# Kernel optimization log

Hardware: AMD Instinct MI355X
Metric: run time of the kernel (lower is better)

The kernel has to match this reference:

```python
"""Hybrid bidirectional encoder trunk (1 layer) applied to two request groups with shared weights.

Inputs:  x_prompt (BATCH, SEQ, D_MODEL), x_sample (DEC_BATCH, DEC_SEQ, D_MODEL), plus weights.
Outputs: (y_prompt (BATCH, SEQ, D_MODEL), y_sample (DEC_BATCH, DEC_SEQ, D_MODEL)).

Per layer: RMSNorm -> one combined input projection whose columns feed
  branch A: bidirectional S5 diagonal complex state-space layer (associative scan) + GLU to D_MODEL,
  branch B: bidirectional HGRN2 gated linear recurrence with state expansion (chunkwise) + per-head RMSNorm,
            swish output gate, projection to D_MODEL,
  per-channel sigmoid gates (from the same projection) merge the two branches, one output projection,
  residual add; RMSNorm -> PEER product-key single-neuron expert retrieval -> residual add.
Final RMSNorm. 16 learned meta tokens are prepended and dropped from the outputs.
"""
import math
import jax, jax.numpy as jnp
from jax import lax
import numpy as np

D_MODEL = 1024
BATCH = 1
SEQ = 16384
DEPTH = 1
DEC_BATCH = 2
DEC_SEQ = 16384

N_META = 16
EPS = 1e-6
S5_WIDTH = D_MODEL // 2
S5_GROUP = 16
S5_GROUPS = S5_WIDTH // S5_GROUP
S5_STATE = 64
S5_DT_MIN = 0.001
S5_DT_MAX = 0.1
HG_WIDTH = D_MODEL // 2
HG_HEAD_DIM = 128
HG_HEADS = HG_WIDTH // HG_HEAD_DIM
HG_CHUNK = 64
HG_PAD = HG_CHUNK - N_META
PEER_HEADS = 8
PEER_KEYS = 128
PEER_EXPERTS = PEER_KEYS * PEER_KEYS
PEER_QDIM = 256
PEER_HALF = PEER_QDIM // 2
PEER_TOPK = 16
PEER_BLOCK = 256
IN_SIZES = (S5_WIDTH, HG_WIDTH, HG_WIDTH, HG_WIDTH, HG_WIDTH, HG_WIDTH, D_MODEL, D_MODEL)
IN_COLS = S5_WIDTH + 5 * HG_WIDTH + 2 * D_MODEL


def rmsnorm(x, g):
    xf = x.astype(jnp.float32)
    y = xf * lax.rsqrt(jnp.mean(xf * xf, axis=-1, keepdims=True) + EPS) * g.astype(jnp.float32)
    return y.astype(x.dtype)


def _s5_combine(e1, e2):
    a1, b1 = e1
    a2, b2 = e2
    return a1 * a2, a2 * b1 + b2


def s5_mixer(u, lam_re, lam_im, log_step, b_re, b_im, c_re, c_im, d_skip):
    bsz, t, _ = u.shape
    f32 = jnp.float32
    uf = u.astype(f32).reshape(bsz, t, S5_GROUPS, S5_GROUP)
    bu = lax.complex(jnp.einsum('gnc,btgc->btgn', b_re.astype(f32), uf),
                     jnp.einsum('gnc,btgc->btgn', b_im.astype(f32), uf))
    state = None
    for direction in (0, 1):
        lam = lax.complex(lam_re[direction].astype(f32), lam_im[direction].astype(f32))
        step = jnp.exp(log_step[direction].astype(f32))[:, None]
        lam_bar = jnp.exp(lam * step)
        x_in = bu * ((lam_bar - 1.0) / lam)
        a = jnp.broadcast_to(lam_bar, x_in.shape)
        _, xs = lax.associative_scan(_s5_combine, (a, x_in), axis=1, reverse=(direction == 1))
        state = xs if state is None else state + xs
    c_mat = lax.complex(c_re.astype(f32), c_im.astype(f32))
    y = jnp.real(jnp.einsum('gcn,btgn->btgc', c_mat, state)).reshape(bsz, t, S5_WIDTH)
    y = y + d_skip.astype(f32) * u.astype(f32)
    return y.astype(u.dtype)


def hgrn2_chunked(q, log_f, k, v):
    bsz, t, h, dk = q.shape
    dv = v.shape[-1]
    n = t // HG_CHUNK

    def to_chunks(z):
        return z.reshape(bsz, n, HG_CHUNK, h, z.shape[-1]).transpose(1, 0, 3, 2, 4)

    qc, gc, kc, vc = to_chunks(q), to_chunks(log_f), to_chunks(k), to_chunks(v)
    b = jnp.cumsum(gc, axis=3)
    b_last = b[:, :, :, -1:, :]
    q_dec = qc * jnp.exp(b)
    k_inv = kc * jnp.exp(-b)
    k_end = kc * jnp.exp(b_last - b)
    mask = jnp.tril(jnp.ones((HG_CHUNK, HG_CHUNK), dtype=bool))
    scores = jnp.where(mask, jnp.einsum('nbhtd,nbhsd->nbhts', q_dec, k_inv), 0.0)
    o_intra = jnp.einsum('nbhts,nbhsv->nbhtv', scores, vc)
    chunk_kv = jnp.einsum('nbhsd,nbhsv->nbhdv', k_end, vc)
    decay = jnp.exp(b_last[:, :, :, 0, :])

    def step(s_prev, xs):
        q_d, dec, kv = xs
        o = jnp.einsum('bhtd,bhdv->bhtv', q_d, s_prev)
        return dec[..., None] * s_prev + kv, o

    s0 = jnp.zeros((bsz, h, dk, dv), jnp.float32)
    _, o_inter = lax.scan(step, s0, (q_dec, decay, chunk_kv))
    o = o_intra + o_inter
    return o.transpose(1, 0, 3, 2, 4).reshape(bsz, t, h, dv)


def hgrn2_mixer(q_pre, f_fwd, f_bwd, i_in, lb, norm_g):
    bsz, t, _ = q_pre.shape

    def heads(z):
        return z.astype(jnp.float32).reshape(bsz, t, HG_HEADS, HG_HEAD_DIM)

    def pad(z):
        return jnp.pad(z, ((0, 0), (HG_PAD, 0), (0, 0), (0, 0)))

    def flip(z):
        return jnp.flip(z, axis=1)

    q = pad(jax.nn.silu(heads(q_pre)))
    v = pad(heads(i_in))
    lbh = lb.astype(jnp.float32).reshape(HG_HEADS, HG_HEAD_DIM)
    o = None
    for direction, f_pre in enumerate((f_fwd, f_bwd)):
        g = lbh + (1.0 - lbh) * jax.nn.sigmoid(heads(f_pre))
        log_f = pad(jnp.log(g))
        k = pad(1.0 - g)
        if direction == 0:
            od = hgrn2_chunked(q, log_f, k, v)
        else:
            od = flip(hgrn2_chunked(flip(q), flip(log_f), flip(k), flip(v)))
        o = od if o is None else o + od
    o = o[:, HG_PAD:]
    o = o * lax.rsqrt(jnp.mean(o * o, axis=-1, keepdims=True) + EPS)
    return o.reshape(bsz, t, HG_WIDTH) * norm_g.astype(jnp.float32)


def peer(h, w_q, keys, u_tab, v_tab):
    bsz, t, d = h.shape
    flat = h.reshape(-1, d)
    n = flat.shape[0]
    nblk = -(-n // PEER_BLOCK)
    flat = jnp.pad(flat, ((0, nblk * PEER_BLOCK - n), (0, 0))).reshape(nblk, PEER_BLOCK, d)

    def block(hb):
        q = (hb @ w_q).reshape(PEER_BLOCK, PEER_HEADS, 2, PEER_HALF)
        s = jnp.einsum('nhpd,hpkd->nhpk', q, keys).astype(jnp.float32)
        s_top, i_top = lax.top_k(s, PEER_TOPK)
        cand = s_top[:, :, 0, :, None] + s_top[:, :, 1, None, :]
        c_top, c_idx = lax.top_k(cand.reshape(PEER_BLOCK, PEER_HEADS, PEER_TOPK * PEER_TOPK), PEER_TOPK)
        i1 = jnp.take_along_axis(i_top[:, :, 0], c_idx // PEER_TOPK, axis=-1)
        i2 = jnp.take_along_axis(i_top[:, :, 1], c_idx % PEER_TOPK, axis=-1)
        expert = i1 * PEER_KEYS + i2
        gate = jax.nn.softmax(c_top, axis=-1)
        act = jax.nn.gelu(jnp.einsum('nd,nhkd->nhk', hb, u_tab[expert]).astype(jnp.float32), approximate=False)
        return jnp.einsum('nhk,nhkd->nd', (gate * act).astype(hb.dtype), v_tab[expert])

    out = lax.map(block, flat).reshape(-1, d)[:n]
    return out.reshape(bsz, t, d)


def encoder(x, meta, norm1_g, w_in, s5_lam_re, s5_lam_im, s5_log_step, s5_b_re, s5_b_im,
            s5_c_re, s5_c_im, s5_d, w_glu, hg_lb, hg_norm_g, w_hg_out, w_out, norm2_g,
            peer_wq, peer_keys, peer_u, peer_v, final_g):
    bsz = x.shape[0]
    meta_b = jnp.broadcast_to(meta.astype(x.dtype)[None], (bsz, N_META, D_MODEL))
    hs = jnp.concatenate([meta_b, x], axis=1)
    lbs = jnp.cumsum(jax.nn.softmax(hg_lb.astype(jnp.float32), axis=0), axis=0)
    split_at = [int(c) for c in np.cumsum(IN_SIZES)[:-1]]
    for l in range(DEPTH):
        h = rmsnorm(hs, norm1_g[l])
        z = h @ w_in[l]
        u_s5, q_pre, f_fwd, f_bwd, i_in, o_gate, gate_a, gate_b = jnp.split(z, split_at, axis=-1)
        y_s5 = s5_mixer(u_s5, s5_lam_re[l], s5_lam_im[l], s5_log_step[l], s5_b_re[l], s5_b_im[l],
                        s5_c_re[l], s5_c_im[l], s5_d[l])
        ga, gb = jnp.split(jax.nn.gelu(y_s5, approximate=False) @ w_glu[l], 2, axis=-1)
        y_a = ga * jax.nn.sigmoid(gb)
        y_hg = hgrn2_mixer(q_pre, f_fwd, f_bwd, i_in, lbs[l], hg_norm_g[l]) * jax.nn.silu(o_gate.astype(jnp.float32))
        y_b = y_hg.astype(hs.dtype) @ w_hg_out[l]
        mixed = jax.nn.sigmoid(gate_a) * y_a + jax.nn.sigmoid(gate_b) * y_b
        hs = hs + mixed @ w_out[l]
        hs = hs + peer(rmsnorm(hs, norm2_g[l]), peer_wq[l], peer_keys[l], peer_u[l], peer_v[l])
    return rmsnorm(hs, final_g)[:, N_META:]


def setup_inputs(seed: int = 0) -> dict:
    key = jax.random.key(seed)
    ks = jax.random.split(key, 26)
    f32 = jnp.float32

    def nrm(k, shape, s):
        return jax.random.normal(k, shape, f32) * s

    lam_shape = (DEPTH, 2, S5_GROUPS, S5_STATE)
    n_idx = jnp.arange(S5_STATE, dtype=f32)
    log_lo, log_hi = math.log(S5_DT_MIN), math.log(S5_DT_MAX)
    return {
        "x_prompt": nrm(ks[0], (BATCH, SEQ, D_MODEL), 1.0),
        "x_sample": nrm(ks[1], (DEC_BATCH, DEC_SEQ, D_MODEL), 1.0),
        "meta": nrm(ks[2], (N_META, D_MODEL), 1.0),
        "norm1_g": 1.0 + nrm(ks[3], (DEPTH, D_MODEL), 0.01),
        "w_in": nrm(ks[4], (DEPTH, D_MODEL, IN_COLS), D_MODEL ** -0.5),
        "s5_lam_re": -0.5 + nrm(ks[5], lam_shape, 0.01),
        "s5_lam_im": math.pi * n_idx + nrm(ks[6], lam_shape, 0.01),
        "s5_log_step": log_lo + jax.random.uniform(ks[7], (DEPTH, 2, S5_GROUPS), f32) * (log_hi - log_lo),
        "s5_b_re": nrm(ks[8], (DEPTH, S5_GROUPS, S5_STATE, S5_GROUP), (2 * S5_GROUP) ** -0.5),
        "s5_b_im": nrm(ks[9], (DEPTH, S5_GROUPS, S5_STATE, S5_GROUP), (2 * S5_GROUP) ** -0.5),
        "s5_c_re": nrm(ks[10], (DEPTH, S5_GROUPS, S5_GROUP, S5_STATE), S5_STATE ** -0.5),
        "s5_c_im": nrm(ks[11], (DEPTH, S5_GROUPS, S5_GROUP, S5_STATE), S5_STATE ** -0.5),
        "s5_d": nrm(ks[12], (DEPTH, S5_WIDTH), 1.0),
        "w_glu": nrm(ks[13], (DEPTH, S5_WIDTH, 2 * D_MODEL), S5_WIDTH ** -0.5),
        "hg_lb": nrm(ks[14], (DEPTH + 1, HG_WIDTH), 0.1),
        "hg_norm_g": 1.0 + nrm(ks[15], (DEPTH, HG_WIDTH), 0.01),
        "w_hg_out": nrm(ks[16], (DEPTH, HG_WIDTH, D_MODEL), HG_WIDTH ** -0.5),
        "w_out": nrm(ks[17], (DEPTH, D_MODEL, D_MODEL), D_MODEL ** -0.5),
        "norm2_g": 1.0 + nrm(ks[18], (DEPTH, D_MODEL), 0.01),
        "peer_wq": nrm(ks[19], (DEPTH, D_MODEL, PEER_HEADS * PEER_QDIM), D_MODEL ** -0.5),
        "peer_keys": nrm(ks[20], (DEPTH, PEER_HEADS, 2, PEER_KEYS, PEER_HALF), PEER_HALF ** -0.5),
        "peer_u": nrm(ks[21], (DEPTH, PEER_EXPERTS, D_MODEL), D_MODEL ** -0.5),
        "peer_v": nrm(ks[22], (DEPTH, PEER_EXPERTS, D_MODEL), 0.2),
        "final_g": 1.0 + nrm(ks[23], (D_MODEL,), 0.01),
    }


def reference(x_prompt, x_sample, meta, norm1_g, w_in, s5_lam_re, s5_lam_im, s5_log_step, s5_b_re,
              s5_b_im, s5_c_re, s5_c_im, s5_d, w_glu, hg_lb, hg_norm_g, w_hg_out, w_out, norm2_g,
              peer_wq, peer_keys, peer_u, peer_v, final_g):
    y_prompt = encoder(x_prompt, meta, norm1_g, w_in, s5_lam_re, s5_lam_im, s5_log_step, s5_b_re,
                       s5_b_im, s5_c_re, s5_c_im, s5_d, w_glu, hg_lb, hg_norm_g, w_hg_out, w_out,
                       norm2_g, peer_wq, peer_keys, peer_u, peer_v, final_g)
    y_sample = encoder(x_sample, meta, norm1_g, w_in, s5_lam_re, s5_lam_im, s5_log_step, s5_b_re,
                       s5_b_im, s5_c_re, s5_c_im, s5_d, w_glu, hg_lb, hg_norm_g, w_hg_out, w_out,
                       norm2_g, peer_wq, peer_keys, peer_u, peer_v, final_g)
    return (y_prompt, y_sample)
```

## Files before the change

### kernel.hip

```cpp
#include <hip/hip_runtime.h>
#include <hip/hip_cooperative_groups.h>
#include <cstdio>
#include <cstdint>
#include <cmath>
namespace cg = cooperative_groups;

typedef unsigned short u16;
typedef __attribute__((ext_vector_type(8))) short bf16x8;
typedef __attribute__((ext_vector_type(16))) float f32x16;

#define MFMA32(a, b, c) __builtin_amdgcn_mfma_f32_32x32x16_bf16((a), (b), (c), 0, 0, 0)
#define ROWMAP(r, lane) (((r) & 3) + 8 * ((r) >> 2) + 4 * ((lane) >> 5))

constexpr int TP = 16448;
constexpr int NP = 3 * TP;
constexpr int NCH = 257;
constexpr int NCHT = 771;
constexpr int NR = 49152;
constexpr int ZLD = 2560;
constexpr int NTHR = 512;
constexpr int VSM = 64512;
constexpr int SMEM_BYTES = 2 * 256 * 136 * 2;

constexpr size_t OFF_WIN = 0;
constexpr size_t OFF_WGLU = OFF_WIN + 5120ull * 1024 * 2;
constexpr size_t OFF_WHG = OFF_WGLU + 2048ull * 512 * 2;
constexpr size_t OFF_WOUT = OFF_WHG + 1024ull * 512 * 2;
constexpr size_t OFF_WQ = OFF_WOUT + 1024ull * 1024 * 2;
constexpr size_t OFF_KEYS = OFF_WQ + 2048ull * 1024 * 2;
constexpr size_t OFF_H = OFF_KEYS + 16ull * 128 * 128 * 2;
constexpr size_t OFF_ZA = OFF_H + (size_t)NP * 1024 * 2;
constexpr size_t OFF_KV = OFF_ZA + (size_t)NP * 2560 * 2;
constexpr size_t OFF_DEC = OFF_KV + 8ull * 257 * 16384 * 2;
constexpr size_t OFF_YHG = OFF_DEC + 8ull * 257 * 128 * 4;
constexpr size_t OFF_CNT = OFF_YHG + (size_t)NP * 512 * 2;
constexpr size_t WS_TOTAL = OFF_CNT + 256;
constexpr size_t O2_PW = 0;
constexpr size_t O2_COEF = O2_PW + 32ull * 2 * 65 * 64 * 8;
constexpr size_t O2_KTAB = O2_COEF + 32ull * 2 * 64 * 8;
constexpr size_t O2_MCAT = O2_KTAB + 32ull * 2 * 64 * 256 * 4;
constexpr size_t O2_QM = O2_MCAT + 32ull * 1024 * 1280 * 2;
constexpr size_t O2_E = O2_QM + 32ull * 256 * 1024 * 2;
constexpr size_t O2_CARRY = O2_E + 32ull * 771 * 256 * 4;
constexpr size_t O2_YS5 = O2_CARRY + 32ull * 771 * 256 * 2;
constexpr size_t O2_TOTAL = O2_YS5 + (size_t)NP * 512 * 2;
static_assert(WS_TOTAL <= 536870912ull, "ws too big");
static_assert(O2_TOTAL <= 201326592ull, "out scratch too big");

struct Params {
  const float* in[24];
  float* out;
  char* ws;
};


__device__ __forceinline__ int tid_() { int v = threadIdx.x; asm volatile("" : "+v"(v)); return v; }
__device__ __forceinline__ int bid_() { int v = blockIdx.x; asm volatile("" : "+s"(v)); return v; }
#define IDX_DECL const int tidx_ = tid_(); const int bidx_ = bid_(); (void)tidx_; (void)bidx_;
typedef __attribute__((ext_vector_type(2))) __bf16 bf16v2_t;
typedef __attribute__((ext_vector_type(2))) float f32v2_t;
__device__ __forceinline__ u16 f2bf(float f) { return __builtin_bit_cast(u16, (__bf16)f); }
__device__ __forceinline__ float bf2f(u16 h) { return __uint_as_float(((unsigned)h) << 16); }
__device__ __forceinline__ unsigned pack2(float a, float b) { f32v2_t v = {a, b}; return __builtin_bit_cast(unsigned, __builtin_convertvector(v, bf16v2_t)); }
__device__ __forceinline__ float lo2f(unsigned u) { return __uint_as_float(u << 16); }
__device__ __forceinline__ float hi2f(unsigned u) { return __uint_as_float(u & 0xFFFF0000u); }
__device__ __forceinline__ float sigm(float x) { return __builtin_amdgcn_rcpf(1.f + __expf(-x)); }
__device__ __forceinline__ float silu(float x) { return x * __builtin_amdgcn_rcpf(1.f + __expf(-x)); }
__device__ __forceinline__ float gelu(float x) { return 0.5f * x * (1.f + erff(x * 0.70710678118654752f)); }
__device__ __forceinline__ const float* xrow(const Params& p, int r) {
  return (r < 16384) ? (p.in[0] + (size_t)r * 1024) : (p.in[1] + (size_t)(r - 16384) * 1024);
}
__device__ __forceinline__ float wsum(float v) {
  v += __shfl_xor(v, 1); v += __shfl_xor(v, 2); v += __shfl_xor(v, 4);
  v += __shfl_xor(v, 8); v += __shfl_xor(v, 16); v += __shfl_xor(v, 32);
  return v;
}
__device__ __forceinline__ void ins16(float (&a)[16], float v) {
#pragma unroll
  for (int j = 0; j < 16; j++) { float hi = fmaxf(a[j], v); v = fminf(a[j], v); a[j] = hi; }
}
__device__ __forceinline__ uint4 zero4() { return make_uint4(0u, 0u, 0u, 0u); }


__device__ __forceinline__ bool xcd_tile(int it, int MT, int NT, int& mt, int& nt) {
  IDX_DECL
  constexpr int MH = 4;
  const int x = bidx_ & 7, lb = bidx_ >> 3, nb = gridDim.x >> 3;
  const int L = lb + it * nb;
  const int per = NT * MH;
  const int jr = L / per, q = L - jr * per;
  const int r = x + 8 * jr;
  mt = r * MH + (q % MH); nt = q / MH;
  return r * MH < MT;
}

template <class LA, class LB>
__device__ __forceinline__ void gemm_main(f32x16 (&acc)[2][2], const int K, LA la, LB lb, char* smem, const int tid) {
  u16* sA = (u16*)smem;
  u16* sB = sA + 128 * 72;
  const int lane = tid & 63, w = tid >> 6, wm = w >> 1, wn = w & 1;
#pragma unroll
  for (int i = 0; i < 2; i++)
#pragma unroll
    for (int j = 0; j < 2; j++)
#pragma unroll
      for (int r = 0; r < 16; r++) acc[i][j][r] = 0.f;
  uint4 ra[4], rb[4];
#pragma unroll
  for (int i = 0; i < 4; i++) {
    const int id = tid + 256 * i;
    ra[i] = la(id >> 3, (id & 7) * 8);
    rb[i] = lb(id >> 3, (id & 7) * 8);
  }
  for (int k0 = 0; k0 < K; k0 += 64) {
    __syncthreads();
#pragma unroll
    for (int i = 0; i < 4; i++) {
      const int id = tid + 256 * i;
      const int r = id >> 3, kc = (id & 7) * 8;
      *(uint4*)&sA[r * 72 + kc] = ra[i];
      *(uint4*)&sB[r * 72 + kc] = rb[i];
    }
    __syncthreads();
    if (k0 + 64 < K) {
#pragma unroll
      for (int i = 0; i < 4; i++) {
        const int id = tid + 256 * i;
        ra[i] = la(id >> 3, k0 + 64 + (id & 7) * 8);
        rb[i] = lb(id >> 3, k0 + 64 + (id & 7) * 8);
      }
    }
#pragma unroll
    for (int kk = 0; kk < 4; kk++) {
      const int ko = kk * 16 + 8 * (lane >> 5);
      const bf16x8 a0 = *(const bf16x8*)&sA[(64 * wm + (lane & 31)) * 72 + ko];
      const bf16x8 a1 = *(const bf16x8*)&sA[(64 * wm + 32 + (lane & 31)) * 72 + ko];
      const bf16x8 b0 = *(const bf16x8*)&sB[(64 * wn + (lane & 31)) * 72 + ko];
      const bf16x8 b1 = *(const bf16x8*)&sB[(64 * wn + 32 + (lane & 31)) * 72 + ko];
      acc[0][0] = MFMA32(a0, b0, acc[0][0]);
      acc[0][1] = MFMA32(a0, b1, acc[0][1]);
      acc[1][0] = MFMA32(a1, b0, acc[1][0]);
      acc[1][1] = MFMA32(a1, b1, acc[1][1]);
    }
  }
}


typedef __attribute__((ext_vector_type(4))) float f32x4;
__device__ __forceinline__ int lds_byte(int r, int c) {
  const int st = (r >> 4) * 2 + (c >> 5), ob = (r & 15) * 64 + (c & 31) * 2;
  return st * 1024 + (ob ^ (((ob >> 9) & 1) << 5));
}
__device__ __forceinline__ void stage_rc(int b, int& R, int& C) {
  const int st = b >> 10, sb = b & 1023, swz = sb ^ (((sb >> 9) & 1) << 5);
  R = (st >> 1) * 16 + (swz >> 6);
  C = (st & 1) * 32 + ((swz & 63) >> 1);
}
#define WAIT_V0() asm volatile("s_waitcnt vmcnt(0)" ::: "memory")
template <class PA, class PB>
__device__ __forceinline__ void gemm512(f32x4 (&acc)[8][4], const int K, PA pa, PB pb, char* smem, const int tid) {
  constexpr int TILE_B = 256 * 64 * 2, STAGE_B = 2 * TILE_B;
  const int wid = tid >> 6, lane = tid & 63, wr = wid >> 2, wc = wid & 3, fr = lane & 15, fq = lane >> 4;
  int sR[4], sC[4];
#pragma unroll
  for (int i = 0; i < 4; i++) stage_rc(wid * 1024 + i * 8192 + lane * 16, sR[i], sC[i]);
#pragma unroll
  for (int m = 0; m < 8; m++)
#pragma unroll
    for (int n = 0; n < 4; n++) { acc[m][n][0] = 0.f; acc[m][n][1] = 0.f; acc[m][n][2] = 0.f; acc[m][n][3] = 0.f; }
#define GLDS_STAGE(buf, kt)                                                                                   \
  _Pragma("unroll") for (int i = 0; i < 4; i++) {                                                             \
    __builtin_amdgcn_global_load_lds((const unsigned*)pa(sR[i], (kt) * 64 + sC[i]),                           \
                                     (unsigned*)(smem + (buf) * STAGE_B + wid * 1024 + i * 8192), 16, 0, 0);  \
    __builtin_amdgcn_global_load_lds((const unsigned*)pb(sR[i], (kt) * 64 + sC[i]),                           \
                                     (unsigned*)(smem + (buf) * STAGE_B + TILE_B + wid * 1024 + i * 8192), 16, 0, 0); \
  }
  __syncthreads();
  GLDS_STAGE(0, 0)
  WAIT_V0();
  __syncthreads();
  const int nt = K >> 6;
  for (int t = 0; t < nt; t++) {
    const int cur = t & 1;
    if (t + 1 < nt) { GLDS_STAGE(cur ^ 1, t + 1) }
    const char* sa = smem + cur * STAGE_B;
    const char* sb = sa + TILE_B;
#pragma unroll
    for (int ks = 0; ks < 2; ks++) {
      bf16x8 At[8], Bf[4];
// ... 681 lines not shown
    __syncthreads();
    const int vcol = h * 128 + 32 * w + (lane & 31);
    const float gn = ng[vcol];
#pragma unroll
    for (int i = 0; i < 2; i++)
#pragma unroll
      for (int r = 0; r < 16; r++) {
        const int tt = 32 * i + ROWMAP(r, lane);
        const float ms = (part[tt] + part[64 + tt] + part[128 + tt] + part[192 + tt]) * (1.f / 128.f);
        YHG[(row0 + tt) * 512 + vcol] = f2bf(o[i][r] * rsqrtf(ms + 1e-6f) * gn);
      }
  }
}

__device__ __forceinline__ void ph_g2(const Params& p, char* smem) {
  IDX_DECL
  const u16* A = (const u16*)((char*)p.out + O2_YS5);
  const u16* W = (const u16*)(p.ws + OFF_WGLU);
  const u16* ZB = (const u16*)(p.ws + OFF_ZA);
  u16* MIX = (u16*)(p.ws + OFF_H);
  const int tid = tidx_;
  u16* Ct = (u16*)smem;
  for (int tile = bidx_; tile < (NR / 256) * 8; tile += gridDim.x) {
    const int mt = tile >> 3, nt = tile & 7;
    const int m0 = prow(mt * 256), n0 = nt * 256;
    f32x4 acc[8][4];
    const u16* Ab = A + (size_t)m0 * 512;
    const u16* Bb = W + (size_t)n0 * 512;
    auto pa = [&](int r, int k) -> const u16* { return Ab + (r * 512 + k); };
    auto pb = [&](int r, int k) -> const u16* { return Bb + (r * 512 + k); };
    gemm512(acc, 512, pa, pb, smem, tid);
    EPI_DECL
    STAGE512(Ct, v_)
    __syncthreads();
    const int cb = n0 >> 1;
#pragma unroll 2
    for (int q = 0; q < 8; q++) {
      const int id = te + 512 * q, row = id >> 4, oc = (id & 15) * 8;
      const size_t gm = (size_t)(m0 + row);
      const u16* cp = &Ct[row * 264 + (oc >> 4) * 32 + (oc & 15)];
      const uint4 ga = *(const uint4*)cp, gb = *(const uint4*)(cp + 16);
      const uint4 sg = *(const uint4*)(ZB + gm * 2048 + cb + oc);
      uint4 o;
      o.x = pack2(lo2f(sg.x) * lo2f(ga.x) * sigm(lo2f(gb.x)), hi2f(sg.x) * hi2f(ga.x) * sigm(hi2f(gb.x)));
      o.y = pack2(lo2f(sg.y) * lo2f(ga.y) * sigm(lo2f(gb.y)), hi2f(sg.y) * hi2f(ga.y) * sigm(hi2f(gb.y)));
      o.z = pack2(lo2f(sg.z) * lo2f(ga.z) * sigm(lo2f(gb.z)), hi2f(sg.z) * hi2f(ga.z) * sigm(hi2f(gb.z)));
      o.w = pack2(lo2f(sg.w) * lo2f(ga.w) * sigm(lo2f(gb.w)), hi2f(sg.w) * hi2f(ga.w) * sigm(hi2f(gb.w)));
      *(uint4*)(MIX + gm * 1024 + cb + oc) = o;
    }
  }
}

__device__ __forceinline__ void ph_g3(const Params& p, char* smem) {
  IDX_DECL
  const u16* A = (const u16*)(p.ws + OFF_YHG);
  const u16* W = (const u16*)(p.ws + OFF_WHG);
  const u16* ZB = (const u16*)(p.ws + OFF_ZA);
  u16* MIX = (u16*)(p.ws + OFF_H);
  const int tid = tidx_;
  u16* Ct = (u16*)smem;
  for (int tile = bidx_; tile < (NR / 256) * 4; tile += gridDim.x) {
    const int mt = tile >> 2, nt = tile & 3;
    const int m0 = prow(mt * 256), n0 = nt * 256;
    f32x4 acc[8][4];
    const u16* Ab = A + (size_t)m0 * 512;
    const u16* Bb = W + (size_t)n0 * 512;
    auto pa = [&](int r, int k) -> const u16* { return Ab + (r * 512 + k); };
    auto pb = [&](int r, int k) -> const u16* { return Bb + (r * 512 + k); };
    gemm512(acc, 512, pa, pb, smem, tid);
    EPI_DECL
    STAGE512(Ct, v_)
    __syncthreads();
#pragma unroll 2
    for (int q = 0; q < 16; q++) {
      const int id = te + 512 * q, row = id >> 5, c8 = (id & 31) * 8;
      const size_t gm = (size_t)(m0 + row);
      const int col = n0 + c8;
      uint4* dst = (uint4*)(MIX + gm * 1024 + col);
      *dst = fma8v(*dst, *(const uint4*)(ZB + gm * 2048 + 1024 + col), *(const uint4*)&Ct[row * 264 + c8]);
    }
  }
}

__device__ __forceinline__ void ph_g23(const Params& p, char* smem) {
  IDX_DECL
  const u16* A5 = (const u16*)((char*)p.out + O2_YS5);
  const u16* AH = (const u16*)(p.ws + OFF_YHG);
  const u16* WG = (const u16*)(p.ws + OFF_WGLU);
  const u16* WH = (const u16*)(p.ws + OFF_WHG);
  const u16* ZB = (const u16*)(p.ws + OFF_ZA);
  u16* MIX = (u16*)(p.ws + OFF_H);
  const int tid = tidx_;
  u16* Ct = (u16*)smem;
  for (int tile = bidx_; tile < (NR / 256) * 4; tile += gridDim.x) {
    const int mt = tile >> 2, nt = tile & 3;
    const int m0 = prow(mt * 256), n0 = nt * 256;
    f32x4 acc[8][4];
    {
      const u16* Ab = AH + (size_t)m0 * 512;
      const u16* Bb = WH + (size_t)n0 * 512;
      auto pa = [&](int r, int k) -> const u16* { return Ab + (r * 512 + k); };
      auto pb = [&](int r, int k) -> const u16* { return Bb + (r * 512 + k); };
      gemm512(acc, 512, pa, pb, smem, tid);
    }
    EPI_DECL
    STAGE512(Ct, v_)
    __syncthreads();
#pragma unroll 1
    for (int half = 0; half < 2; half++) {
#pragma unroll 2
      for (int q = 0; q < 8; q++) {
        const int id = te + 512 * q, row = id >> 4, oc = (id & 15) * 8;
        const size_t gm = (size_t)(m0 + row);
        const int col = n0 + half * 128 + oc;
        *(uint4*)(MIX + gm * 1024 + col) = mul8(*(const uint4*)(ZB + gm * 2048 + 1024 + col), *(const uint4*)&Ct[row * 264 + half * 128 + oc]);
      }
    }
#pragma unroll 1
    for (int half = 0; half < 2; half++) {
      {
        const u16* Ab = A5 + (size_t)m0 * 512;
        const u16* Bb = WG + (size_t)(2 * n0 + half * 256) * 512;
        auto pa = [&](int r, int k) -> const u16* { return Ab + (r * 512 + k); };
        auto pb = [&](int r, int k) -> const u16* { return Bb + (r * 512 + k); };
        gemm512(acc, 512, pa, pb, smem, tid);
      }
      STAGE512(Ct, v_)
      __syncthreads();
#pragma unroll 2
      for (int q = 0; q < 8; q++) {
        const int id = te + 512 * q, row = id >> 4, oc = (id & 15) * 8;
        const size_t gm = (size_t)(m0 + row);
        const int col = n0 + half * 128 + oc;
        const u16* cp = &Ct[row * 264 + (oc >> 4) * 32 + (oc & 15)];
        const uint4 ga = *(const uint4*)cp, gb = *(const uint4*)(cp + 16);
        const uint4 sg = *(const uint4*)(ZB + gm * 2048 + col);
        uint4* dst = (uint4*)(MIX + gm * 1024 + col);
        const uint4 mo = *dst;
        uint4 o;
        o.x = pack2(lo2f(mo.x) + lo2f(sg.x) * lo2f(ga.x) * sigm(lo2f(gb.x)), hi2f(mo.x) + hi2f(sg.x) * hi2f(ga.x) * sigm(hi2f(gb.x)));
        o.y = pack2(lo2f(mo.y) + lo2f(sg.y) * lo2f(ga.y) * sigm(lo2f(gb.y)), hi2f(mo.y) + hi2f(sg.y) * hi2f(ga.y) * sigm(hi2f(gb.y)));
        o.z = pack2(lo2f(mo.z) + lo2f(sg.z) * lo2f(ga.z) * sigm(lo2f(gb.z)), hi2f(mo.z) + hi2f(sg.z) * hi2f(ga.z) * sigm(hi2f(gb.z)));
        o.w = pack2(lo2f(mo.w) + lo2f(sg.w) * lo2f(ga.w) * sigm(lo2f(gb.w)), hi2f(mo.w) + hi2f(sg.w) * hi2f(ga.w) * sigm(hi2f(gb.w)));
        *dst = o;
      }
    }
  }
}

__device__ __forceinline__ void ph_g4(const Params& p, char* smem) {
  IDX_DECL
  const u16* A = (const u16*)(p.ws + OFF_H);
  const u16* W = (const u16*)(p.ws + OFF_WOUT);
  const int tid = tidx_;
  u16* Ct = (u16*)smem;
  for (int tile = bidx_; tile < (NR / 256) * 4; tile += gridDim.x) {
    const int mt = tile >> 2, nt = tile & 3;
    const int r0 = mt * 256, m0 = prow(r0), n0 = nt * 256;
    f32x4 acc[8][4];
    const u16* Ab = A + (size_t)m0 * 1024;
    const u16* Bb = W + (size_t)n0 * 1024;
    auto pa = [&](int r, int k) -> const u16* { return Ab + (r * 1024 + k); };
    auto pb = [&](int r, int k) -> const u16* { return Bb + (r * 1024 + k); };
    gemm512(acc, 1024, pa, pb, smem, tid);
    EPI_DECL
    STAGE512(Ct, v_)
    __syncthreads();
    const float* xb = xrow(p, r0);
#pragma unroll 4
    for (int q = 0; q < 16; q++) {
      const int id = te + 512 * q, row = id >> 5, c8 = (id & 31) * 8;
      const uint4 c = *(const uint4*)&Ct[row * 264 + c8];
      const float4 xa = *(const float4*)(xb + (size_t)row * 1024 + n0 + c8);
      const float4 xc = *(const float4*)(xb + (size_t)row * 1024 + n0 + c8 + 4);
      float* o = p.out + (size_t)(r0 + row) * 1024 + n0 + c8;
      *(float4*)o = make_float4(xa.x + lo2f(c.x), xa.y + hi2f(c.x), xa.z + lo2f(c.y), xa.w + hi2f(c.y));
      *(float4*)(o + 4) = make_float4(xc.x + lo2f(c.z), xc.y + hi2f(c.z), xc.z + lo2f(c.w), xc.w + hi2f(c.w));
    }
  }
}

__device__ __forceinline__ void ph_norm2(const Params& p) {
  IDX_DECL
  const int lane = tidx_ & 63;
  const int gw = (bidx_ * NTHR + tidx_) >> 6, nw = gridDim.x * (NTHR / 64);
  u16* H2 = (u16*)(p.ws + OFF_ZA);
  const float* g = p.in[18];
  const float4 g0 = ((const float4*)g)[2 * lane], g1 = ((const float4*)g)[2 * lane + 1];
  const float4 g2 = ((const float4*)g)[128 + 2 * lane], g3 = ((const float4*)g)[128 + 2 * lane + 1];
  for (int P = gw; P < NR; P += nw) {
    uint4* dst = (uint4*)(H2 + (size_t)P * 1024);
    const float* src = p.out + (size_t)P * 1024;
    const float4 v0 = ((const float4*)src)[2 * lane], v1 = ((const float4*)src)[2 * lane + 1];
    const float4 v2 = ((const float4*)src)[128 + 2 * lane], v3 = ((const float4*)src)[128 + 2 * lane + 1];
    float ss = v0.x * v0.x + v0.y * v0.y + v0.z * v0.z + v0.w * v0.w + v1.x * v1.x + v1.y * v1.y + v1.z * v1.z + v1.w * v1.w +
               v2.x * v2.x + v2.y * v2.y + v2.z * v2.z + v2.w * v2.w + v3.x * v3.x + v3.y * v3.y + v3.z * v3.z + v3.w * v3.w;
    ss = wsum(ss);
    const float rs = rsqrtf(ss * (1.f / 1024.f) + 1e-6f);
    uint4 o0, o1;
    o0.x = pack2(v0.x * rs * g0.x, v0.y * rs * g0.y); o0.y = pack2(v0.z * rs * g0.z, v0.w * rs * g0.w);
    o0.z = pack2(v1.x * rs * g1.x, v1.y * rs * g1.y); o0.w = pack2(v1.z * rs * g1.z, v1.w * rs * g1.w);
    o1.x = pack2(v2.x * rs * g2.x, v2.y * rs * g2.y); o1.y = pack2(v2.z * rs * g2.z, v2.w * rs * g2.w);
    o1.z = pack2(v3.x * rs * g3.x, v3.y * rs * g3.y); o1.w = pack2(v3.z * rs * g3.z, v3.w * rs * g3.w);
    dst[lane] = o0; dst[64 + lane] = o1;
  }
}


__device__ __forceinline__ void sort32_desc(float (&a)[32]) {
#pragma unroll
  for (int ks = 1; ks <= 5; ks++) {
#pragma unroll
    for (int js = ks - 1; js >= 0; js--) {
#pragma unroll
      for (int i = 0; i < 32; i++) {
        const int k = 1 << ks, j = 1 << js, l = i ^ j;
        if (l > i) {
          const bool desc = ((i & k) == 0);
          const float hi = fmaxf(a[i], a[l]), lo = fminf(a[i], a[l]);
          a[i] = desc ? hi : lo; a[l] = desc ? lo : hi;
        }
      }
    }
  }
}
__device__ __forceinline__ void merge16_desc(float (&t)[16], const float (&b)[16]) {
#pragma unroll
  for (int i = 0; i < 16; i++) t[i] = fmaxf(t[i], b[15 - i]);
#pragma unroll
  for (int js = 3; js >= 0; js--) {
#pragma unroll
    for (int i = 0; i < 16; i++) {
      const int j = 1 << js, l = i ^ j;
      if (l > i) { const float hi = fmaxf(t[i], t[l]), lo = fminf(t[i], t[l]); t[i] = hi; t[l] = lo; }
    }
  }
}

__device__ __forceinline__ void ph_peer_q(const Params& p, char* smem) {
  IDX_DECL
  const u16* H2 = (const u16*)(p.ws + OFF_ZA);
  const u16* W = (const u16*)(p.ws + OFF_WQ);
  const u16* KY = (const u16*)(p.ws + OFF_KEYS);
  float* TK = (float*)(p.ws + OFF_YHG);
  u16* Ct = (u16*)smem;
  float* Sc = (float*)smem;
  const int tid = tidx_;
  for (int tile = bidx_; tile < 192 * 8; tile += gridDim.x) {
    const int ch = tile / (192 * 4), rem = tile - ch * (192 * 4);
    const int mt = rem >> 2, h = ch * 4 + (rem & 3);
    const int m0 = mt * 256, n0 = h * 256;
    f32x4 acc[8][4];
    const u16* Ab = H2 + (size_t)m0 * 1024;
    const u16* Bb = W + (size_t)n0 * 1024;
    auto pa = [&](int r, int k) -> const u16* { return Ab + (r * 1024 + k); };
    auto pb = [&](int r, int k) -> const u16* { return Bb + (r * 1024 + k); };
    gemm512(acc, 1024, pa, pb, smem, tid);
    EPI_DECL
#pragma unroll
    for (int m = 0; m < 8; m++) {
#pragma unroll
      for (int n = 0; n < 4; n++)
#pragma unroll
        for (int j = 0; j < 4; j++)
          Ct[(ewc >> 1) * (256 * 136) + (128 * ewr + 16 * m + 4 * efq + j) * 136 + (ewc & 1) * 64 + 16 * n + efr] = f2bf(acc[m][n][j]);
      __builtin_amdgcn_sched_barrier(0);
    }
    __syncthreads();
    const int row = te >> 1, hf = te & 1;
#pragma unroll 1
    for (int pp = 0; pp < 2; pp++) {
      f32x4 sc[8][2];
#pragma unroll
      for (int m = 0; m < 8; m++)
#pragma unroll
        for (int n = 0; n < 2; n++) { sc[m][n][0] = 0.f; sc[m][n][1] = 0.f; sc[m][n][2] = 0.f; sc[m][n][3] = 0.f; }
      const u16* kb = KY + (size_t)(h * 2 + pp) * 16384;
      const u16* qh = Ct + pp * (256 * 136);
#pragma unroll
      for (int ks = 0; ks < 4; ks++) {
        bf16x8 Bf[2];
#pragma unroll
        for (int n = 0; n < 2; n++) Bf[n] = *(const bf16x8*)(kb + (32 * ewc + 16 * n + efr) * 128 + ks * 32 + efq * 8);
#pragma unroll
        for (int m = 0; m < 8; m++) {
          const bf16x8 At = *(const bf16x8*)&qh[(128 * ewr + 16 * m + efr) * 136 + ks * 32 + efq * 8];
#pragma unroll
          for (int n = 0; n < 2; n++) sc[m][n] = __builtin_amdgcn_mfma_f32_16x16x32_bf16(At, Bf[n], sc[m][n], 0, 0, 0);
        }
      }
      __syncthreads();
      float a[16];
#pragma unroll 1
      for (int half = 0; half < 2; half++) {
        if ((ewc >> 1) == half) {
#pragma unroll
          for (int m = 0; m < 8; m++)
#pragma unroll
            for (int n = 0; n < 2; n++)
#pragma unroll
              for (int j = 0; j < 4; j++)
                Sc[(128 * ewr + 16 * m + 4 * efq + j) * 65 + (ewc & 1) * 32 + 16 * n + efr] = sc[m][n][j];
        }
        __syncthreads();
        float v[32];
#pragma unroll
        for (int kk = 0; kk < 32; kk++) {
          const int key = hf * 32 + kk;
          const float x = Sc[row * 65 + key];
          v[kk] = __uint_as_float((__float_as_uint(x) & ~127u) | (unsigned)(127 - (half * 64 + key)));
        }
        sort32_desc(v);
        if (half == 0) {
#pragma unroll
          for (int i = 0; i < 16; i++) a[i] = v[i];
        } else {
          float b2[16];
#pragma unroll
          for (int i = 0; i < 16; i++) b2[i] = v[i];
          merge16_desc(a, b2);
        }
        __syncthreads();
      }
      float b[16];
#pragma unroll
      for (int i = 0; i < 16; i++) b[i] = __shfl_xor(a[i], 1);
      merge16_desc(a, b);
      float* dst = TK + ((size_t)(m0 + row) * 16 + h * 2 + pp) * 16 + hf * 8;
      float4 o0, o1;
      o0.x = hf ? a[8] : a[0]; o0.y = hf ? a[9] : a[1]; o0.z = hf ? a[10] : a[2]; o0.w = hf ? a[11] : a[3];
      o1.x = hf ? a[12] : a[4]; o1.y = hf ? a[13] : a[5]; o1.z = hf ? a[14] : a[6]; o1.w = hf ? a[15] : a[7];
      ((float4*)dst)[0] = o0; ((float4*)dst)[1] = o1;
    }
  }
}

typedef __attribute__((ext_vector_type(2))) __bf16 bf16x2_t;
__device__ __forceinline__ float dot2bf(unsigned a, unsigned b, float c) {
  return __builtin_amdgcn_fdot2_f32_bf16(__builtin_bit_cast(bf16x2_t, a), __builtin_bit_cast(bf16x2_t, b), c, false);
}
__device__ __forceinline__ float dot8bf(const uint4 a, const uint4 b, float c) {
  c = dot2bf(a.x, b.x, c); c = dot2bf(a.y, b.y, c); c = dot2bf(a.z, b.z, c); c = dot2bf(a.w, b.w, c);
  return c;
}
__device__ __forceinline__ void wave_sync() {
  __builtin_amdgcn_fence(__ATOMIC_RELEASE, "wavefront");
  __builtin_amdgcn_wave_barrier();
  __builtin_amdgcn_fence(__ATOMIC_ACQUIRE, "wavefront");
}
__device__ __forceinline__ void fma8(float (&acc)[16], int o, const uint4 v, float w) {
  acc[o + 0] += w * lo2f(v.x); acc[o + 1] += w * hi2f(v.x); acc[o + 2] += w * lo2f(v.y); acc[o + 3] += w * hi2f(v.y);
  acc[o + 4] += w * lo2f(v.z); acc[o + 5] += w * hi2f(v.z); acc[o + 6] += w * lo2f(v.w); acc[o + 7] += w * hi2f(v.w);
}

__device__ __forceinline__ void ph_peer_final(const Params& p, char* smem) {
  IDX_DECL
  const u16* H2 = (const u16*)(p.ws + OFF_ZA);
  const float* TK = (const float*)(p.ws + OFF_YHG);
  const unsigned char* U8 = (const unsigned char*)(p.ws + OFF_KV);
  const unsigned char* V8 = U8 + (size_t)16384 * 1024;
  const float* SU = (const float*)(V8 + (size_t)16384 * 1024);
  const float* SV = SU + 16384;
  const float* fg = p.in[23];
  const int tid = tidx_, lane = tid & 63, w = tid >> 6;
  int* sel_e = (int*)smem + w * 512;
  float* sel_g = (float*)(smem + 16384) + w * 512;
  const float4 fg0 = ((const float4*)fg)[4 * lane], fg1 = ((const float4*)fg)[4 * lane + 1];
  const float4 fg2 = ((const float4*)fg)[4 * lane + 2], fg3 = ((const float4*)fg)[4 * lane + 3];
  const int b0 = lane & 1, b1 = (lane >> 1) & 1, b2 = (lane >> 2) & 1;
  unsigned* cnt = (unsigned*)(p.ws + OFF_CNT);
  __syncthreads();
  for (;;) {
    unsigned g0 = 0;
    if (lane == 0) g0 = atomicAdd(cnt, 1u);
    const int grp = (int)__builtin_amdgcn_readfirstlane(g0);
    if (grp >= NR / 4) break;
    const int base = grp * 4;
    wave_sync();
    if (lane < 32) {
      const int tk = lane >> 3, hh = lane & 7;
      const int token = base + tk;
      const float* t1 = TK + ((size_t)token * 16 + hh * 2) * 16;
      const float* t2 = t1 + 16;
      float s1[16], s2[16];
#pragma unroll
      for (int q = 0; q < 4; q++) {
        const float4 x = ((const float4*)t1)[q], y = ((const float4*)t2)[q];
        s1[4 * q] = x.x; s1[4 * q + 1] = x.y; s1[4 * q + 2] = x.z; s1[4 * q + 3] = x.w;
        s2[4 * q] = y.x; s2[4 * q + 1] = y.y; s2[4 * q + 2] = y.z; s2[4 * q + 3] = y.w;
      }
      float a[16];
#pragma unroll
      for (int i = 0; i < 16; i++) a[i] = -INFINITY;
#pragma unroll
      for (int i = 0; i < 16; i++)
#pragma unroll
        for (int j = 0; j < 16; j++)
          if ((i + 1) * (j + 1) <= 16) {
            const float sum = s1[i] + s2[j];
            const unsigned u = (__float_as_uint(sum) & ~255u) | (unsigned)(255 - (i * 16 + j));
            ins16(a, __uint_as_float(u));
          }
      float e[16], den = 0.f;
#pragma unroll
      for (int r = 0; r < 16; r++) { e[r] = __expf(a[r] - a[0]); den += e[r]; }
      const float inv = 1.f / den;
#pragma unroll
      for (int r = 0; r < 16; r++) {
        const int code = 255 - (int)(__float_as_uint(a[r]) & 255u);
        const int i1 = 127 - (int)(__float_as_uint(t1[code >> 4]) & 127u);
        const int i2 = 127 - (int)(__float_as_uint(t2[code & 15]) & 127u);
        sel_e[tk * 128 + hh * 16 + r] = i1 * 128 + i2;
        sel_g[tk * 128 + hh * 16 + r] = e[r] * inv;
      }
    }
    wave_sync();
#pragma unroll 1
    for (int tk = 0; tk < 4; tk++) {
      const int token = base + tk;
      const int* se = sel_e + tk * 128;
      const float* sg = sel_g + tk * 128;
      float hr[16];
      {
        const uint4 h0 = ((const uint4*)(H2 + (size_t)token * 1024))[2 * lane];
        const uint4 h1 = ((const uint4*)(H2 + (size_t)token * 1024))[2 * lane + 1];
        hr[0] = lo2f(h0.x); hr[1] = hi2f(h0.x); hr[2] = lo2f(h0.y); hr[3] = hi2f(h0.y);
        hr[4] = lo2f(h0.z); hr[5] = hi2f(h0.z); hr[6] = lo2f(h0.w); hr[7] = hi2f(h0.w);
        hr[8] = lo2f(h1.x); hr[9] = hi2f(h1.x); hr[10] = lo2f(h1.y); hr[11] = hi2f(h1.y);
        hr[12] = lo2f(h1.z); hr[13] = hi2f(h1.z); hr[14] = lo2f(h1.w); hr[15] = hi2f(h1.w);
      }
      float acc[16];
#pragma unroll
      for (int q = 0; q < 16; q++) acc[q] = 0.f;
#pragma unroll 1
      for (int sb = 0; sb < 16; sb++) {
        uint4 ua[8], va[8];
#pragma unroll
        for (int j = 0; j < 8; j++) {
          const int id = se[sb * 8 + j];
          ua[j] = ((const uint4*)(U8 + (size_t)id * 1024))[lane];
        }
#pragma unroll
        for (int j = 0; j < 8; j++) {
          const int id = se[sb * 8 + j];
          va[j] = ((const uint4*)(V8 + (size_t)id * 1024))[lane];
        }
        const int myid = se[sb * 8 + (lane & 7)];
        const float su = SU[myid], sv = SV[myid];
        float pr[8];
#pragma unroll
        for (int j = 0; j < 8; j++) pr[j] = dot16_fp8(ua[j], hr, 0.f);
        float q4[4], r2[2];
#pragma unroll
        for (int i = 0; i < 4; i++) q4[i] = (b0 ? pr[2 * i + 1] : pr[2 * i]) + __shfl_xor(b0 ? pr[2 * i] : pr[2 * i + 1], 1);
#pragma unroll
        for (int i = 0; i < 2; i++) r2[i] = (b1 ? q4[2 * i + 1] : q4[2 * i]) + __shfl_xor(b1 ? q4[2 * i] : q4[2 * i + 1], 2);
        float s = (b2 ? r2[1] : r2[0]) + __shfl_xor(b2 ? r2[0] : r2[1], 4);
        s += __shfl_xor(s, 8); s += __shfl_xor(s, 16); s += __shfl_xor(s, 32);
        const float wgt = sg[sb * 8 + (lane & 7)] * gelu(s * su) * sv;
#pragma unroll
        for (int j = 0; j < 8; j++) {
          const float wj = __uint_as_float(__builtin_amdgcn_readlane(__float_as_uint(wgt), j));
          fma16_fp8(acc, va[j], wj);
        }
      }
      float* orow = p.out + (size_t)token * 1024;
      const float4 x0 = ((const float4*)orow)[4 * lane], x1 = ((const float4*)orow)[4 * lane + 1];
      const float4 x2 = ((const float4*)orow)[4 * lane + 2], x3 = ((const float4*)orow)[4 * lane + 3];
      acc[0] += x0.x; acc[1] += x0.y; acc[2] += x0.z; acc[3] += x0.w;
      acc[4] += x1.x; acc[5] += x1.y; acc[6] += x1.z; acc[7] += x1.w;
      acc[8] += x2.x; acc[9] += x2.y; acc[10] += x2.z; acc[11] += x2.w;
      acc[12] += x3.x; acc[13] += x3.y; acc[14] += x3.z; acc[15] += x3.w;
      float ss = 0.f;
#pragma unroll
      for (int q = 0; q < 16; q++) ss += acc[q] * acc[q];
      ss = wsum(ss);
      const float rs = rsqrtf(ss * (1.f / 1024.f) + 1e-6f);
      ((float4*)orow)[4 * lane] = make_float4(acc[0] * rs * fg0.x, acc[1] * rs * fg0.y, acc[2] * rs * fg0.z, acc[3] * rs * fg0.w);
      ((float4*)orow)[4 * lane + 1] = make_float4(acc[4] * rs * fg1.x, acc[5] * rs * fg1.y, acc[6] * rs * fg1.z, acc[7] * rs * fg1.w);
      ((float4*)orow)[4 * lane + 2] = make_float4(acc[8] * rs * fg2.x, acc[9] * rs * fg2.y, acc[10] * rs * fg2.z, acc[11] * rs * fg2.w);
      ((float4*)orow)[4 * lane + 3] = make_float4(acc[12] * rs * fg3.x, acc[13] * rs * fg3.y, acc[14] * rs * fg3.z, acc[15] * rs * fg3.w);
    }
  }
}


__device__ __forceinline__ void gbar(unsigned* cnt, unsigned target) {
  asm volatile("s_waitcnt vmcnt(0)" ::: "memory");
  __syncthreads();
  if (threadIdx.x == 0) {
    __threadfence();
    asm volatile("s_waitcnt vmcnt(0)" ::: "memory");
    __hip_atomic_fetch_add(cnt, 1u, __ATOMIC_RELAXED, __HIP_MEMORY_SCOPE_AGENT);
    while (__hip_atomic_load(cnt, __ATOMIC_RELAXED, __HIP_MEMORY_SCOPE_AGENT) < target) __builtin_amdgcn_s_sleep(1);
    __threadfence();
    asm volatile("s_waitcnt vmcnt(0)" ::: "memory");
  }
  __syncthreads();
}

__global__ void __launch_bounds__(512, 2) mega(Params p) {
  IDX_DECL
  cg::grid_group grid = cg::this_grid();
  unsigned* gcnt = (unsigned*)(p.ws + OFF_CNT) + 32;
  unsigned gk = 0;
  extern __shared__ __attribute__((aligned(1024))) char smem[];

  if (bidx_ == 0 && tidx_ < 64) ((unsigned*)(p.ws + OFF_CNT))[tidx_] = 0u;
  tconv(p.in[4], (u16*)(p.ws + OFF_WIN), 1024, 5120, false);
  tconv(p.in[13], (u16*)(p.ws + OFF_WGLU), 512, 2048, true);
  tconv(p.in[16], (u16*)(p.ws + OFF_WHG), 512, 1024, false);
  tconv(p.in[17], (u16*)(p.ws + OFF_WOUT), 1024, 1024, false);
  tconv(p.in[19], (u16*)(p.ws + OFF_WQ), 1024, 2048, false);
  pconv(p.in[20], (u16*)(p.ws + OFF_KEYS), 16ull * 128 * 128);
  ph_norm1(p);
  ph_s5_pw(p);
  grid.sync();
  ph_s5_tabs(p);
  ph_g1(p, 0, smem);
  gbar(gcnt, (++gk) * gridDim.x);
  ph_s5_mpart(p);
  ph_s5_egemm(p, smem);
  ph_h1(p, 0, smem);
  gbar(gcnt, (++gk) * gridDim.x);
  ph_s5_carry(p);
  ph_h2(p);
  gbar(gcnt, (++gk) * gridDim.x);
  ph_s5_final(p, smem);
  ph_h3(p, 0, smem);
  gbar(gcnt, (++gk) * gridDim.x);
  for (int seq = 1; seq < 3; seq++) {
    ph_h1(p, seq, smem);
    gbar(gcnt, (++gk) * gridDim.x);
    ph_h2(p);
    gbar(gcnt, (++gk) * gridDim.x);
    ph_h3(p, seq, smem);
    gbar(gcnt, (++gk) * gridDim.x);
  }
  ph_g1(p, 1, smem);
  conv_fp8(p.in[21], (unsigned char*)(p.ws + OFF_KV), (float*)(p.ws + OFF_KV + 2 * 16384ull * 1024));
  conv_fp8(p.in[22], (unsigned char*)(p.ws + OFF_KV) + 16384ull * 1024, (float*)(p.ws + OFF_KV + 2 * 16384ull * 1024) + 16384);
  gbar(gcnt, (++gk) * gridDim.x);
  ph_g23(p, smem);
  gbar(gcnt, (++gk) * gridDim.x);
  ph_g4(p, smem);
  gbar(gcnt, (++gk) * gridDim.x);
  ph_norm2(p);
  gbar(gcnt, (++gk) * gridDim.x);
  ph_peer_q(p, smem);
  gbar(gcnt, (++gk) * gridDim.x);
  ph_peer_final(p, smem);
}

extern "C" void kernel_launch(void* const* d_in, const int* in_sizes, int n_in,
                              void* d_out, int out_size, void* d_ws, size_t ws_size,
                              hipStream_t stream) {
  static int grid_blocks = 0;
  if (!grid_blocks) {
    int dev = 0, cus = 0, per_cu = 0;
    (void)hipGetDevice(&dev);
    (void)hipDeviceGetAttribute(&cus, hipDeviceAttributeMultiprocessorCount, dev);
    (void)hipFuncSetAttribute((const void*)mega, hipFuncAttributeMaxDynamicSharedMemorySize, SMEM_BYTES);
    (void)hipOccupancyMaxActiveBlocksPerMultiprocessor(&per_cu, mega, NTHR, SMEM_BYTES);
    if (per_cu > 1) per_cu = 1;
    if (per_cu < 1) per_cu = 1;
    grid_blocks = cus * per_cu;
  }
  Params p{};
  for (int i = 0; i < 24; i++) p.in[i] = (const float*)d_in[i];
  p.out = (float*)d_out;
  p.ws = (char*)d_ws;
  void* args[] = {&p};
  hipError_t e = hipLaunchCooperativeKernel((void*)mega, dim3(grid_blocks), dim3(NTHR), args, SMEM_BYTES, stream);
  if (e != hipSuccess) fprintf(stderr, "cooperative launch failed: %s (grid %d)\n", hipGetErrorString(e), grid_blocks);
}
```

Baseline: 4.432 ms.

## Fuse second RMSNorm into output-projection epilogue and defer scaling downstream

The residual-add epilogue of the output projection now also writes the gain-scaled bf16 activations and per-row partial sums of squares. The separate norm2 phase and its grid barrier are removed. The per-row rsqrt scale is applied later, in the PEER query GEMM epilogue and in the expert-score dot products. This saves a full pass over the fp32 residual stream and one global sync, at the cost of extra stores and a small workspace buffer. It also changes rounding, since bf16 values are stored before normalization.

```diff
diff --git a/kernel.hip b/kernel.hip
--- a/kernel.hip
+++ b/kernel.hip
@@ -34,7 +34,8 @@
 constexpr size_t OFF_DEC = OFF_KV + 8ull * 257 * 16384 * 2;
 constexpr size_t OFF_YHG = OFF_DEC + 8ull * 257 * 128 * 4;
 constexpr size_t OFF_CNT = OFF_YHG + (size_t)NP * 512 * 2;
-constexpr size_t WS_TOTAL = OFF_CNT + 256;
+constexpr size_t OFF_RSS = OFF_CNT + 256;
+constexpr size_t WS_TOTAL = OFF_RSS + (size_t)NR * 16;
 constexpr size_t O2_PW = 0;
 constexpr size_t O2_COEF = O2_PW + 32ull * 2 * 65 * 64 * 8;
 constexpr size_t O2_KTAB = O2_COEF + 32ull * 2 * 64 * 8;
@@ -1022,6 +1023,9 @@
   IDX_DECL
   const u16* A = (const u16*)(p.ws + OFF_H);
   const u16* W = (const u16*)(p.ws + OFF_WOUT);
+  u16* H2o = (u16*)(p.ws + OFF_ZA);
+  float* rss = (float*)(p.ws + OFF_RSS);
+  const float* g2 = p.in[18];
   const int tid = tidx_;
   u16* Ct = (u16*)smem;
   for (int tile = bidx_; tile < (NR / 256) * 4; tile += gridDim.x) {
@@ -1037,15 +1041,25 @@
     STAGE512(Ct, v_)
     __syncthreads();
     const float* xb = xrow(p, r0);
-#pragma unroll 4
+#pragma unroll 2
     for (int q = 0; q < 16; q++) {
       const int id = te + 512 * q, row = id >> 5, c8 = (id & 31) * 8;
       const uint4 c = *(const uint4*)&Ct[row * 264 + c8];
       const float4 xa = *(const float4*)(xb + (size_t)row * 1024 + n0 + c8);
       const float4 xc = *(const float4*)(xb + (size_t)row * 1024 + n0 + c8 + 4);
+      const float4 ga = *(const float4*)(g2 + n0 + c8), gc = *(const float4*)(g2 + n0 + c8 + 4);
+      const float h0 = xa.x + lo2f(c.x), h1 = xa.y + hi2f(c.x), h2 = xa.z + lo2f(c.y), h3 = xa.w + hi2f(c.y);
+      const float h4 = xc.x + lo2f(c.z), h5 = xc.y + hi2f(c.z), h6 = xc.z + lo2f(c.w), h7 = xc.w + hi2f(c.w);
       float* o = p.out + (size_t)(r0 + row) * 1024 + n0 + c8;
-      *(float4*)o = make_float4(xa.x + lo2f(c.x), xa.y + hi2f(c.x), xa.z + lo2f(c.y), xa.w + hi2f(c.y));
-      *(float4*)(o + 4) = make_float4(xc.x + lo2f(c.z), xc.y + hi2f(c.z), xc.z + lo2f(c.w), xc.w + hi2f(c.w));
+      *(float4*)o = make_float4(h0, h1, h2, h3);
+      *(float4*)(o + 4) = make_float4(h4, h5, h6, h7);
+      uint4 hb;
+      hb.x = pack2(h0 * ga.x, h1 * ga.y); hb.y = pack2(h2 * ga.z, h3 * ga.w);
+      hb.z = pack2(h4 * gc.x, h5 * gc.y); hb.w = pack2(h6 * gc.z, h7 * gc.w);
+      *(uint4*)(H2o + (size_t)(r0 + row) * 1024 + n0 + c8) = hb;
+      float ss = h0 * h0 + h1 * h1 + h2 * h2 + h3 * h3 + h4 * h4 + h5 * h5 + h6 * h6 + h7 * h7;
+      ss += __shfl_xor(ss, 1); ss += __shfl_xor(ss, 2); ss += __shfl_xor(ss, 4); ss += __shfl_xor(ss, 8); ss += __shfl_xor(ss, 16);
+      if ((te & 31) == 0) rss[(size_t)(r0 + row) * 4 + nt] = ss;
     }
   }
 }
@@ -1113,6 +1127,7 @@
   const u16* W = (const u16*)(p.ws + OFF_WQ);
   const u16* KY = (const u16*)(p.ws + OFF_KEYS);
   float* TK = (float*)(p.ws + OFF_YHG);
+  const float* rssq = (const float*)(p.ws + OFF_RSS);
   u16* Ct = (u16*)smem;
   float* Sc = (float*)smem;
   const int tid = tidx_;
@@ -1129,11 +1144,17 @@
     EPI_DECL
 #pragma unroll
     for (int m = 0; m < 8; m++) {
+      float rs4[4];
+#pragma unroll
+      for (int j = 0; j < 4; j++) {
+        const float4 r4 = *(const float4*)(rssq + (size_t)(m0 + 128 * ewr + 16 * m + 4 * efq + j) * 4);
+        rs4[j] = rsqrtf(((r4.x + r4.y) + (r4.z + r4.w)) * (1.f / 1024.f) + 1e-6f);
+      }
 #pragma unroll
       for (int n = 0; n < 4; n++)
 #pragma unroll
         for (int j = 0; j < 4; j++)
-          Ct[(ewc >> 1) * (256 * 136) + (128 * ewr + 16 * m + 4 * efq + j) * 136 + (ewc & 1) * 64 + 16 * n + efr] = f2bf(acc[m][n][j]);
+          Ct[(ewc >> 1) * (256 * 136) + (128 * ewr + 16 * m + 4 * efq + j) * 136 + (ewc & 1) * 64 + 16 * n + efr] = f2bf(acc[m][n][j] * rs4[j]);
       __builtin_amdgcn_sched_barrier(0);
     }
     __syncthreads();
@@ -1290,6 +1311,8 @@
       const int token = base + tk;
       const int* se = sel_e + tk * 128;
       const float* sg = sel_g + tk * 128;
+      const float4 r4 = ((const float4*)(p.ws + OFF_RSS))[token];
+      const float rstd = rsqrtf(((r4.x + r4.y) + (r4.z + r4.w)) * (1.f / 1024.f) + 1e-6f);
       float hr[16];
       {
         const uint4 h0 = ((const uint4*)(H2 + (size_t)token * 1024))[2 * lane];
@@ -1327,7 +1350,7 @@
         for (int i = 0; i < 2; i++) r2[i] = (b1 ? q4[2 * i + 1] : q4[2 * i]) + __shfl_xor(b1 ? q4[2 * i] : q4[2 * i + 1], 2);
         float s = (b2 ? r2[1] : r2[0]) + __shfl_xor(b2 ? r2[0] : r2[1], 4);
         s += __shfl_xor(s, 8); s += __shfl_xor(s, 16); s += __shfl_xor(s, 32);
-        const float wgt = sg[sb * 8 + (lane & 7)] * gelu(s * su) * sv;
+        const float wgt = sg[sb * 8 + (lane & 7)] * gelu(s * su * rstd) * sv;
 #pragma unroll
         for (int j = 0; j < 8; j++) {
           const float wj = __uint_as_float(__builtin_amdgcn_readlane(__float_as_uint(wgt), j));
@@ -1415,8 +1438,6 @@
   gbar(gcnt, (++gk) * gridDim.x);
   ph_g4(p, smem);
   gbar(gcnt, (++gk) * gridDim.x);
-  ph_norm2(p);
-  gbar(gcnt, (++gk) * gridDim.x);
   ph_peer_q(p, smem);
   gbar(gcnt, (++gk) * gridDim.x);
   ph_peer_final(p, smem);
```

After: 4.386 ms. About the same (-1.0%).
